# Kernel tuning notes

Measured on AMD Instinct MI355X. Metric: run time of the kernel, lower is better.

## Reference

```python
"""Hybrid decoder trunk: 4 pre-RMSNorm residual layers (YOCO-style dual path).

Layers 0..N_A-1 : chunked causal gMLP spatial-gating token mixer + causal ConvFFN.
After layer N_A-1: one shared K/V/forget-gate side computed from the residual stream.
Layers N_A..DEPTH-1 : forgetting attention (FoX) reading the shared K/V/forget-gate
                     cumulative sums, own query/output-gate projections, + ConvFFN.
Final RMSNorm.

Input  x: (BATCH, SEQ, D_MODEL) float32
Output  : (BATCH, SEQ, D_MODEL)
"""
import jax, jax.numpy as jnp
from jax import lax

D_MODEL = 2048
BATCH = 4
SEQ = 4096
DEPTH = 4

N_A = DEPTH // 2
N_B = DEPTH - N_A

CHUNK = 128
A_WIDTH = D_MODEL
A_GROUPS = 16
A_GROUP_DIM = A_WIDTH // A_GROUPS

N_HEADS = 16
HEAD_DIM = 128
ATT_WIDTH = N_HEADS * HEAD_DIM
Q_BLOCK = 128

FFN_DIM = 5632
CONV_W = 3

EPS = 1e-6


def rmsnorm(x, g):
    xf = x.astype(jnp.float32)
    r = lax.rsqrt(jnp.mean(xf * xf, axis=-1, keepdims=True) + EPS)
    return (xf * r).astype(x.dtype) * g


def chunked_gmlp(xn, w_in, v_norm, w_s, b_s, w_out):
    """u * (W_s v + b) with W_s a per-group causal (lower-triangular) CHUNK x CHUNK matrix."""
    B, S, _ = xn.shape
    z = jax.nn.gelu(xn @ w_in, approximate=False)
    u, v = jnp.split(z, 2, axis=-1)
    v = rmsnorm(v, v_norm)
    v = v.reshape(B, S // CHUNK, CHUNK, A_GROUPS, A_GROUP_DIM)
    causal = jnp.tril(jnp.ones((CHUNK, CHUNK), dtype=bool))
    w = jnp.where(causal[None], w_s, jnp.zeros_like(w_s))
    mixed = jnp.einsum('gts,bnsgc->bntgc', w, v) + b_s.T[:, :, None]
    gated = u * mixed.reshape(B, S, A_WIDTH)
    return gated @ w_out


def conv_ffn(xn, w_up, conv_w, conv_b, w_down):
    """up-projection -> causal depthwise conv (width 3) -> SiLU gate * value -> down."""
    S = xn.shape[1]
    h = xn @ w_up
    hp = jnp.pad(h, ((0, 0), (CONV_W - 1, 0), (0, 0)))
    h = sum(hp[:, k:k + S] * conv_w[k] for k in range(CONV_W)) + conv_b
    gate, val = jnp.split(h, 2, axis=-1)
    return (jax.nn.silu(gate) * val) @ w_down


def fox_shared_kv(h, kv_norm, w_kvf, b_f, k_norm):
    """Shared key side: keys (QK-normed), values, cumulative log forget gates."""
    B, S, _ = h.shape
    xn = rmsnorm(h, kv_norm)
    kvf = xn @ w_kvf
    k = kvf[..., :ATT_WIDTH].reshape(B, S, N_HEADS, HEAD_DIM)
    v = kvf[..., ATT_WIDTH:2 * ATT_WIDTH].reshape(B, S, N_HEADS, HEAD_DIM)
    f = kvf[..., 2 * ATT_WIDTH:] + b_f
    k = rmsnorm(k, k_norm).transpose(0, 2, 1, 3)
    v = v.transpose(0, 2, 1, 3)
    log_f = jax.nn.log_sigmoid(f.astype(jnp.float32))
    c = jnp.cumsum(log_f, axis=1).transpose(0, 2, 1)
    return k, v, c


def forgetting_attention(xn, w_qg, q_norm, w_out, k, v, c):
    """softmax(q.k/sqrt(d) + c[t] - c[s]) over s <= t, swept in 128-query blocks."""
    B, S, _ = xn.shape
    qg = xn @ w_qg
    q, g = jnp.split(qg, 2, axis=-1)
    q = rmsnorm(q.reshape(B, S, N_HEADS, HEAD_DIM), q_norm).transpose(0, 2, 1, 3)
    scale = HEAD_DIM ** -0.5
    outs = []
    for i in range(S // Q_BLOCK):
        lo, hi = i * Q_BLOCK, (i + 1) * Q_BLOCK
        qb = q[:, :, lo:hi]
        kb = k[:, :, :hi]
        vb = v[:, :, :hi]
        s = (jnp.einsum('bhqd,bhkd->bhqk', qb, kb).astype(jnp.float32) * scale
             + c[:, :, lo:hi, None] - c[:, :, None, :hi])
        mask = (lo + jnp.arange(Q_BLOCK))[:, None] >= jnp.arange(hi)[None, :]
        s = jnp.where(mask, s, -jnp.inf)
        p = jax.nn.softmax(s, axis=-1).astype(vb.dtype)
        outs.append(jnp.einsum('bhqk,bhkd->bhqd', p, vb))
    o = jnp.concatenate(outs, axis=2).transpose(0, 2, 1, 3).reshape(B, S, ATT_WIDTH)
    o = o * jax.nn.sigmoid(g)
    return o @ w_out


def setup_inputs(seed: int = 0) -> dict:
    key = jax.random.key(seed)
    ks = jax.random.split(key, 24)
    f32 = jnp.float32

    def nrm(k, shape, scale):
        return jax.random.normal(k, shape, f32) * scale

    def gain(k, shape):
        return 1.0 + 0.02 * jax.random.normal(k, shape, f32)

    return {
        "x": jax.random.normal(ks[0], (BATCH, SEQ, D_MODEL), f32),
        "a_norm": gain(ks[1], (N_A, D_MODEL)),
        "a_w_in": nrm(ks[2], (N_A, D_MODEL, 2 * A_WIDTH), D_MODEL ** -0.5),
        "a_v_norm": gain(ks[3], (N_A, A_WIDTH)),
        "a_w_s": nrm(ks[4], (N_A, A_GROUPS, CHUNK, CHUNK), 0.5 * CHUNK ** -0.5),
        "a_b_s": 1.0 + 0.1 * jax.random.normal(ks[5], (N_A, A_GROUPS, CHUNK), f32),
        "a_w_out": nrm(ks[6], (N_A, A_WIDTH, D_MODEL), A_WIDTH ** -0.5),
        "kv_norm": gain(ks[7], (D_MODEL,)),
        "w_kvf": nrm(ks[8], (D_MODEL, 2 * ATT_WIDTH + N_HEADS), D_MODEL ** -0.5),
        "b_f": jax.random.uniform(ks[9], (N_HEADS,), f32, 2.0, 5.0),
        "k_norm": gain(ks[10], (HEAD_DIM,)),
        "b_norm": gain(ks[11], (N_B, D_MODEL)),
        "b_w_qg": nrm(ks[12], (N_B, D_MODEL, 2 * ATT_WIDTH), D_MODEL ** -0.5),
        "q_norm": gain(ks[13], (N_B, HEAD_DIM)),
        "b_w_out": nrm(ks[14], (N_B, ATT_WIDTH, D_MODEL), ATT_WIDTH ** -0.5),
        "f_norm": gain(ks[15], (DEPTH, D_MODEL)),
        "f_w_up": nrm(ks[16], (DEPTH, D_MODEL, 2 * FFN_DIM), D_MODEL ** -0.5),
        "f_conv_w": jnp.zeros((DEPTH, CONV_W, 2 * FFN_DIM), f32).at[:, CONV_W - 1].set(1.0)
                    + nrm(ks[17], (DEPTH, CONV_W, 2 * FFN_DIM), 0.3),
        "f_conv_b": nrm(ks[18], (DEPTH, 2 * FFN_DIM), 0.01),
        "f_w_down": nrm(ks[19], (DEPTH, FFN_DIM, D_MODEL), FFN_DIM ** -0.5),
        "final_norm": gain(ks[20], (D_MODEL,)),
    }


def reference(x, a_norm, a_w_in, a_v_norm, a_w_s, a_b_s, a_w_out,
              kv_norm, w_kvf, b_f, k_norm,
              b_norm, b_w_qg, q_norm, b_w_out,
              f_norm, f_w_up, f_conv_w, f_conv_b, f_w_down, final_norm):
    h = x
    k_sh = v_sh = c_sh = None
    for l in range(DEPTH):
        if l < N_A:
            h = h + chunked_gmlp(rmsnorm(h, a_norm[l]), a_w_in[l], a_v_norm[l],
                                 a_w_s[l], a_b_s[l], a_w_out[l])
        else:
            j = l - N_A
            h = h + forgetting_attention(rmsnorm(h, b_norm[j]), b_w_qg[j], q_norm[j],
                                         b_w_out[j], k_sh, v_sh, c_sh)
        h = h + conv_ffn(rmsnorm(h, f_norm[l]), f_w_up[l], f_conv_w[l],
                         f_conv_b[l], f_w_down[l])
        if l == N_A - 1:
            k_sh, v_sh, c_sh = fox_shared_kv(h, kv_norm, w_kvf, b_f, k_norm)
    return rmsnorm(h, final_norm)
```

## Files before the change

### kernel.hip

```cpp
#include <hip/hip_runtime.h>
#include <hip/hip_cooperative_groups.h>
#include <hip/hip_bf16.h>
#include <cstdio>
#include <cstdint>
namespace cg = cooperative_groups;
__device__ __forceinline__ int opaque_tid() { int t = threadIdx.x; asm volatile("" : "+v"(t)); return t; }
namespace pg8 {
#define PG8_LAS __attribute__((address_space(3)))
typedef unsigned short bf16_t;
typedef short bf16x8 __attribute__((ext_vector_type(8)));
typedef float f32x4 __attribute__((ext_vector_type(4)));
typedef unsigned u32x4 __attribute__((ext_vector_type(4)));
constexpr int BM = 256, BK = 64, HALF = 128, HTB = HALF * BK * 2  , STAGE_BYTES = 8 * HTB, NXCD = 8, WGM = 8;

__host__ __device__ __forceinline__ int lds_byte(int r, int c) { const int st = (r >> 4) * 2 + (c >> 5), rr = r & 15, cc = c & 31, ob = rr * 64 + cc * 2; return st * 1024 + (ob ^ (((ob >> 9) & 1) << 5)); }
__host__ __device__ __forceinline__ void stage_rc(int b, int& R, int& C) { const int st = b / 1024, sb = b % 1024, swz = sb ^ (((sb >> 9) & 1) << 5); R = (st >> 1) * 16 + swz / 64; C = (st & 1) * 32 + (swz % 64) / 2; }
__host__ __device__ __forceinline__ int perm32(int rho) { const int n = rho >> 4, i = rho & 15; return 8 * (i >> 2) + 4 * n + (i & 3); }

struct Unit { int pm, pn; };
struct Gemm { const bf16_t* A; const bf16_t* Bt; int M, N, K; };

struct StaticOrder {
    int nM, nN, nwg, G, c;
    __host__ __device__ void init(int M, int N, int G_, int c_) { nM = M / BM; nN = N / BM; nwg = nM * nN; G = G_; c = c_; }
    __host__ __device__ bool next(int i, Unit& u) const {
        const long L = (long)i * G + c; if (L >= nwg) return false;
        int wgid = (int)L; { const int q = nwg / NXCD, r = nwg % NXCD, xcd = wgid % NXCD, off = wgid / NXCD; wgid = (xcd < r ? xcd * (q + 1) : r * (q + 1) + (xcd - r) * q) + off; }
        const int nig = WGM * nN, gid = wgid / nig, fm = gid * WGM, gsz = (nM - fm) < WGM ? (nM - fm) : WGM;
        u.pm = fm + ((wgid % nig) % gsz); u.pn = (wgid % nig) / gsz; return true;
    }
    __device__ __forceinline__ void a_ready(const Unit&) const {}
    __device__ __forceinline__ void done(const Unit&) const {}
};

__device__ __forceinline__ unsigned cvt_pk_bf16(float lo, float hi) { unsigned r; asm volatile("v_cvt_pk_bf16_f32 %0, %1, %2" : "=v"(r) : "v"(lo), "v"(hi)); return r; }
typedef float f32x2 __attribute__((ext_vector_type(2)));
__device__ __forceinline__ f32x2 gelu_pk(f32x2 v) {
    const f32x2 av = __builtin_elementwise_abs(v), d = av * 0.2316418882f + 1.0f;
    f32x2 t; t.x = __builtin_amdgcn_rcpf(d.x); t.y = __builtin_amdgcn_rcpf(d.y);
    f32x2 q = t * 0.5307027145f + (-0.7265760135f); q = q * t + 0.7107068705f; q = q * t + (-0.142248368f); q = q * t + 0.127414796f; q = q * t;
    const f32x2 s = (v * v) * (-0.72134752044f);
    f32x2 e; e.x = __builtin_amdgcn_exp2f(s.x); e.y = __builtin_amdgcn_exp2f(s.y);
    const f32x2 m = v * (q * e), r = v - m;
    f32x2 o; o.x = v.x < 0.f ? m.x : r.x; o.y = v.y < 0.f ? m.y : r.y; return o;
}
template <int MODE> struct EpiBf {
    static constexpr bool PERM = true, AFTER_DRAIN = false;
    bf16_t* O; int ldc; int split_pn; float* ss;
    __device__ __forceinline__ void operator()(const f32x4 (&acc)[2][2][4][2], const Unit& u, int wr, int wc, int fr, int fq) const {
        const int row0 = u.pm * BM + wr * 64 + fr, col0 = u.pn * BM + wc * 32 + 8 * fq;
        const bool up = u.pn >= split_pn;
#pragma unroll
        for (int ai = 0; ai < 2; ++ai)
#pragma unroll
            for (int m = 0; m < 4; ++m) { const int row = row0 + ai * HALF + m * 16; bf16_t* rowp = O + (size_t)row * ldc + col0; float s = 0.f;
#pragma unroll
                for (int bj = 0; bj < 2; ++bj) { f32x4 v0 = acc[ai][bj][m][0], v1 = acc[ai][bj][m][1];
                    if (MODE == 1) { f32x2 a = gelu_pk((f32x2){v0[0], v0[1]}), b = gelu_pk((f32x2){v0[2], v0[3]}), c = gelu_pk((f32x2){v1[0], v1[1]}), d = gelu_pk((f32x2){v1[2], v1[3]});
                        v0 = (f32x4){a.x, a.y, b.x, b.y}; v1 = (f32x4){c.x, c.y, d.x, d.y};
                        s += (v0[0] * v0[0] + v0[1] * v0[1]) + (v0[2] * v0[2] + v0[3] * v0[3]) + (v1[0] * v1[0] + v1[1] * v1[1]) + (v1[2] * v1[2] + v1[3] * v1[3]); }
                    if (MODE == 2) { if (up) {
#pragma unroll
                        for (int e = 0; e < 4; ++e) { v0[e] = __builtin_amdgcn_rcpf(1.0f + __builtin_amdgcn_exp2f(-1.4426950408889634f * v0[e])); v1[e] = __builtin_amdgcn_rcpf(1.0f + __builtin_amdgcn_exp2f(-1.4426950408889634f * v1[e])); } } }
                    u32x4 w; w.x = cvt_pk_bf16(v0[0], v0[1]); w.y = cvt_pk_bf16(v0[2], v0[3]); w.z = cvt_pk_bf16(v1[0], v1[1]); w.w = cvt_pk_bf16(v1[2], v1[3]);
                    *(u32x4*)(rowp + bj * HALF) = w; }
                if (MODE == 1) { if (up) { s += __shfl_xor(s, 16); s += __shfl_xor(s, 32); if (fq == 0) ss[(size_t)row * 32 + (u.pn - split_pn) * 4 + wc] = s; } } }
    }
};
struct EpiRes {
    static constexpr bool PERM = false, AFTER_DRAIN = false;
    const float* base; float* out; int ldc;
    __device__ __forceinline__ void operator()(const f32x4 (&acc)[2][2][4][2], const Unit& u, int wr, int wc, int fr, int fq) const {
        const int col0 = u.pn * BM + wc * 32 + 4 * fq;
#pragma unroll
        for (int ai = 0; ai < 2; ++ai)
#pragma unroll
            for (int m = 0; m < 4; ++m) { const size_t off = (size_t)(u.pm * BM + ai * HALF + wr * 64 + m * 16 + fr) * ldc + col0; f32x4 b[2][2];
#pragma unroll
                for (int bj = 0; bj < 2; ++bj)
#pragma unroll
                    for (int n = 0; n < 2; ++n) b[bj][n] = *(const f32x4*)(base + off + bj * HALF + n * 16);
#pragma unroll
                for (int bj = 0; bj < 2; ++bj)
#pragma unroll
                    for (int n = 0; n < 2; ++n) *(f32x4*)(out + off + bj * HALF + n * 16) = b[bj][n] + acc[ai][bj][m][n];
                if (m & 1) asm volatile("" ::: "memory"); }
    }
};
template <class Epi, class Sched, bool ALIGN_EPI = false, bool SP2 = false>
__device__ __forceinline__ void gemm_phase(PG8_LAS unsigned char* lds, const Gemm g, const Sched& S, const Epi& E) {
    const int tid = opaque_tid(), wid = __builtin_amdgcn_readfirstlane(tid >> 6), lane = tid & 63, wr = wid >> 2, wc = wid & 3, fr = lane & 15, fq = lane >> 4;
    const int K = g.K, nt = K / BK;
    unsigned voffA[2], voffB[2];
#pragma unroll
    for (int i = 0; i < 2; ++i) { int R, C; stage_rc(tid * 16 + i * 8192, R, C); const int Rb = Epi::PERM ? ((R & ~31) + perm32(R & 31)) : R;
        voffA[i] = (unsigned)(R * K + C) * 2u; voffB[i] = (unsigned)(Rb * K + C) * 2u; }
    const size_t kstep = (size_t)(BK * 2);
    const size_t hstep = (size_t)HALF * K * 2;
    const size_t tstep = 2 * hstep;
    const unsigned ldsw = (unsigned)wid * 1024u;
    const int aoff = lds_byte(wr * 64 + fr, fq * 8), boff = lds_byte(wc * 32 + fr, fq * 8);
#define PG8_SA(b, h) (((b) * 2 + (h)) * HTB)
#define PG8_SB(b, h) ((4 + (b) * 2 + (h)) * HTB)
#define PG8_STAGE(bufoff, gbase, voff) do { _Pragma("unroll") for (int _i = 0; _i < 2; ++_i) \
        __builtin_amdgcn_global_load_lds((const unsigned*)((const char*)(gbase) + (voff)[_i]), (PG8_LAS unsigned*)(lds + (bufoff) + ldsw + _i * 8192), 16, 0, 0); } while (0)
#define PG8_LDA(dst, b, h) do { _Pragma("unroll") for (int m = 0; m < 4; ++m) _Pragma("unroll") for (int k = 0; k < 2; ++k) dst[m][k] = *(const PG8_LAS bf16x8*)(lds + PG8_SA(b, h) + aoff + m * 2048 + k * 1024); } while (0)
#define PG8_LDB(dst, b, h) do { _Pragma("unroll") for (int n = 0; n < 2; ++n) _Pragma("unroll") for (int k = 0; k < 2; ++k) dst[n][k] = *(const PG8_LAS bf16x8*)(lds + PG8_SB(b, h) + boff + n * 2048 + k * 1024); } while (0)
#define PG8_MMA(ai, bj, At, Bt) do { __builtin_amdgcn_s_setprio(1); _Pragma("unroll") for (int m = 0; m < 4; ++m) _Pragma("unroll") for (int n = 0; n < 2; ++n) _Pragma("unroll") for (int k = 0; k < 2; ++k) \
        acc[ai][bj][m][n] = __builtin_amdgcn_mfma_f32_16x16x32_bf16(Bt[n][k], At[m][k], acc[ai][bj][m][n], 0, 0, 0); __builtin_amdgcn_s_setprio(0); } while (0)
#define PG8_WAIT_V(n) asm volatile("s_waitcnt vmcnt(" #n ")" ::: "memory")
#define PG8_WAIT_L(n) asm volatile("s_waitcnt lgkmcnt(" #n ")" ::: "memory")
#define PG8_BAR __builtin_amdgcn_s_barrier()
#define PG8_SCHED __builtin_amdgcn_sched_barrier(0)
    Unit cur, nxt; int ui = 0;
    if (!S.next(0, cur)) return;
    f32x4 acc[2][2][4][2];
#pragma unroll
    for (int a = 0; a < 2; ++a)
#pragma unroll
        for (int b = 0; b < 2; ++b)
#pragma unroll
            for (int m = 0; m < 4; ++m)
#pragma unroll
                for (int n = 0; n < 2; ++n) acc[a][b][m][n] = (f32x4){0.f, 0.f, 0.f, 0.f};
    bf16x8 At[4][2], B0[2][2], B1[2][2];
    const char* cA = (const char*)g.A + (size_t)cur.pm * tstep; const char* cB = (const char*)g.Bt + (size_t)cur.pn * tstep;
    S.a_ready(cur);
    if constexpr (SP2) {
        PG8_STAGE(PG8_SB(0, 0), cB, voffB); PG8_STAGE(PG8_SB(0, 1), cB + hstep, voffB); PG8_STAGE(PG8_SA(0, 0), cA, voffA); PG8_STAGE(PG8_SA(0, 1), cA + hstep, voffA);
        if (wr == 1) PG8_BAR;
        PG8_WAIT_V(2); PG8_BAR;
        PG8_STAGE(PG8_SB(1, 0), cB + kstep, voffB); PG8_STAGE(PG8_SA(1, 0), cA + kstep, voffA); PG8_STAGE(PG8_SB(1, 1), cB + hstep + kstep, voffB);
        PG8_WAIT_V(6); PG8_BAR;
    } else {
        PG8_STAGE(PG8_SB(0, 0), cB, voffB); PG8_STAGE(PG8_SA(0, 0), cA, voffA); PG8_STAGE(PG8_SB(0, 1), cB + hstep, voffB); PG8_STAGE(PG8_SA(0, 1), cA + hstep, voffA);
        if (wr == 1) PG8_BAR;
        PG8_WAIT_V(4); PG8_BAR;
        PG8_STAGE(PG8_SB(1, 0), cB + kstep, voffB); PG8_STAGE(PG8_SA(1, 0), cA + kstep, voffA); PG8_STAGE(PG8_SB(1, 1), cB + hstep + kstep, voffB);
// ... 346 lines not shown
        SwaItem itn = it; int passn = pass + 1, Ln = L;
        if (!more_pass) { passn = 0; Ln = more_item ? L + stride : L; itn = swa_decode(Ln, nqb, nx); }
        const BlockRef<bf16, bf16> nxt = last ? cur : swa_ref(itn, passn, T, seq, nh);
        causal_swa_block<bf16, bf16>(cur, nxt, seq, W, lds, S);
        if (last) break;
        cur = nxt; it = itn; pass = passn; L = Ln;
    }
}
#undef KSWZ
#undef SBAR
}
constexpr int DM = 2048, NB = 4, SEQ = 4096, MT = NB * SEQ, FF = 5632, FF2 = 2 * FF, NH = 16, HD = 128, CH = 128, NG = 16;
constexpr float EPS = 1e-6f;
constexpr int NWAVES = 8, NTHREADS = NWAVES * 64;
constexpr size_t MiB = 1u << 20;
constexpr size_t WS_VSS = 0;
constexpr size_t WS_LOGF = 1 * MiB;
constexpr size_t WS_CA = 2 * MiB;
constexpr size_t WS_WSB = 4 * MiB;
constexpr size_t WS_WF = 5 * MiB;
constexpr size_t WS_W_AIN = 6 * MiB;
constexpr size_t WS_W_AOUT = WS_W_AIN + 32 * MiB;
constexpr size_t WS_W_KV = WS_W_AOUT + 16 * MiB;
constexpr size_t WS_W_QG = WS_W_KV + 16 * MiB;
constexpr size_t WS_W_BOUT = WS_W_QG + 32 * MiB;
constexpr size_t WS_W_UP = WS_W_BOUT + 16 * MiB;
constexpr size_t WS_W_DN = WS_W_UP + 176 * MiB;
constexpr size_t WS_XN = WS_W_DN + 88 * MiB;
constexpr size_t WS_XN2 = WS_XN + 64 * MiB;
constexpr size_t WS_KV = WS_XN2 + 64 * MiB;
constexpr size_t WS_BIG = WS_KV + 128 * MiB;
constexpr size_t WS_ACT = WS_BIG + 352 * MiB;
constexpr size_t WS_SSP = WS_ACT + 176 * MiB;
constexpr size_t WS_END = WS_SSP + 2 * MiB;
constexpr int LDS_BYTES = 147456;

typedef unsigned short bf16_t;
typedef float f32x4 __attribute__((ext_vector_type(4)));
typedef unsigned u32x4 __attribute__((ext_vector_type(4)));
typedef unsigned u32x2 __attribute__((ext_vector_type(2)));
typedef short bf16x8 __attribute__((ext_vector_type(8)));
#define LAS __attribute__((address_space(3)))
__device__ __forceinline__ unsigned pk2(float lo, float hi) { return pg8::cvt_pk_bf16(lo, hi); }
__device__ __forceinline__ float bf_lo(unsigned w) { return __uint_as_float(w << 16); }
__device__ __forceinline__ float bf_hi(unsigned w) { return __uint_as_float(w & 0xffff0000u); }
__device__ __forceinline__ float wave_sum(float v) {
#pragma unroll
    for (int o = 1; o < 64; o <<= 1) v += __shfl_xor(v, o);
    return v;
}
struct Args { const float* in[21]; float* out; unsigned char* ws; };

__device__ __forceinline__ int up_row(int n) { return n < FF ? (n >> 7) * 256 + (n & 127) : ((n - FF) >> 7) * 256 + 128 + ((n - FF) & 127); }
__device__ __forceinline__ void transpose_item(const float* W, int K, int ld, int ncols, bf16_t* WT, int mode, LAS float* scr, int item, int lane) {
    const int nblk = ncols / 32, kb = item / nblk, nb = item % nblk, k0 = 64 * kb, n0 = 32 * nb;
#pragma unroll 8
    for (int i = 0; i < 32; ++i) { const int kk = 2 * i + (lane >> 5); scr[kk * 33 + (lane & 31)] = W[(size_t)(k0 + kk) * ld + n0 + (lane & 31)]; }
    asm volatile("s_waitcnt lgkmcnt(0)" ::: "memory");
    const int c = lane & 7; const int r0 = mode ? up_row(n0) : n0;
#pragma unroll
    for (int j = 0; j < 4; ++j) { const int n = (lane >> 3) + 8 * j; const LAS float* s = scr + (8 * c) * 33 + n;
        u32x4 o; o.x = pk2(s[0 * 33], s[1 * 33]); o.y = pk2(s[2 * 33], s[3 * 33]); o.z = pk2(s[4 * 33], s[5 * 33]); o.w = pk2(s[6 * 33], s[7 * 33]);
        *(u32x4*)(WT + (size_t)(r0 + n) * K + k0 + 8 * c) = o; }
    asm volatile("s_waitcnt lgkmcnt(0)" ::: "memory");
}
__device__ __forceinline__ void transpose_matrix(const float* W, int K, int ld, int ncols, bf16_t* WT, int mode, LAS float* scr, int gw, int NGW, int lane) {
    const int items = (K / 64) * (ncols / 32);
    for (int it = gw; it < items; it += NGW) transpose_item(W, K, ld, ncols, WT, mode, scr, it, lane);
}
template <bool F32OUT>
__device__ __forceinline__ void norm_rows(const float* src, const float* g, void* dst, int gw, int NGW, int lane) {
    for (int m = gw; m < MT; m += NGW) {
        const f32x4* xr = (const f32x4*)(src + (size_t)m * DM) + lane; f32x4 v[8]; float s = 0.f;
#pragma unroll
        for (int j = 0; j < 8; ++j) { v[j] = xr[64 * j]; s += (v[j].x * v[j].x + v[j].y * v[j].y) + (v[j].z * v[j].z + v[j].w * v[j].w); }
        const float r = 1.0f / sqrtf(wave_sum(s) * (1.0f / DM) + EPS);
        const f32x4* gr = (const f32x4*)g + lane;
        if constexpr (F32OUT) { f32x4* o = (f32x4*)((float*)dst + (size_t)m * DM) + lane;
#pragma unroll
            for (int j = 0; j < 8; ++j) o[64 * j] = (v[j] * r) * gr[64 * j]; }
        else { u32x2* o = (u32x2*)((bf16_t*)dst + (size_t)m * DM) + lane;
#pragma unroll
            for (int j = 0; j < 8; ++j) { const f32x4 y = (v[j] * r) * gr[64 * j]; u32x2 w; w.x = pk2(y.x, y.y); w.y = pk2(y.z, y.w); o[64 * j] = w; } }
    }
}
__device__ __forceinline__ void headnorm_rows(bf16_t* buf, int ld, const float* gain, int gw, int NGW, int lane) {
    const f32x4 g0 = *(const f32x4*)(gain + (lane & 15) * 8), g1 = *(const f32x4*)(gain + (lane & 15) * 8 + 4);
    for (int m = gw; m < MT; m += NGW) {
        u32x4* p = (u32x4*)(buf + (size_t)m * ld) + lane; u32x4 w[4];
#pragma unroll
        for (int j = 0; j < 4; ++j) w[j] = p[64 * j];
#pragma unroll
        for (int j = 0; j < 4; ++j) {
            float x[8] = {bf_lo(w[j].x), bf_hi(w[j].x), bf_lo(w[j].y), bf_hi(w[j].y), bf_lo(w[j].z), bf_hi(w[j].z), bf_lo(w[j].w), bf_hi(w[j].w)};
            float s = 0.f;
#pragma unroll
            for (int e = 0; e < 8; ++e) s += x[e] * x[e];
            s += __shfl_xor(s, 1); s += __shfl_xor(s, 2); s += __shfl_xor(s, 4); s += __shfl_xor(s, 8);
            const float r = 1.0f / sqrtf(s * (1.0f / HD) + EPS);
            u32x4 o; o.x = pk2(x[0] * r * g0.x, x[1] * r * g0.y); o.y = pk2(x[2] * r * g0.z, x[3] * r * g0.w); o.z = pk2(x[4] * r * g1.x, x[5] * r * g1.y); o.w = pk2(x[6] * r * g1.z, x[7] * r * g1.w);
            p[64 * j] = o; }
    }
}
__device__ __forceinline__ void fgate_rows(const float* h, const bf16_t* wfh, const bf16_t* wfl, const float* bf, float* logf, int gw, int NGW, int lane) {
    const int fr = lane & 15, fq = lane >> 4;
    for (int rg = gw; rg < MT / 16; rg += NGW) {
        const float* hrow = h + (size_t)(rg * 16 + fr) * DM + 8 * fq; const bf16_t* wh = wfh + fr * DM + 8 * fq; const bf16_t* wl = wfl + fr * DM + 8 * fq;
        f32x4 acc = {0.f, 0.f, 0.f, 0.f}; float ssq = 0.f;
#pragma unroll 4
        for (int ks = 0; ks < DM / 32; ++ks) {
            const f32x4 a0 = *(const f32x4*)(hrow + 32 * ks), a1 = *(const f32x4*)(hrow + 32 * ks + 4);
            ssq += (a0.x * a0.x + a0.y * a0.y) + (a0.z * a0.z + a0.w * a0.w) + (a1.x * a1.x + a1.y * a1.y) + (a1.z * a1.z + a1.w * a1.w);
            u32x4 hi; hi.x = pk2(a0.x, a0.y); hi.y = pk2(a0.z, a0.w); hi.z = pk2(a1.x, a1.y); hi.w = pk2(a1.z, a1.w);
            u32x4 lo; lo.x = pk2(a0.x - bf_lo(hi.x), a0.y - bf_hi(hi.x)); lo.y = pk2(a0.z - bf_lo(hi.y), a0.w - bf_hi(hi.y)); lo.z = pk2(a1.x - bf_lo(hi.z), a1.y - bf_hi(hi.z)); lo.w = pk2(a1.z - bf_lo(hi.w), a1.w - bf_hi(hi.w));
            const bf16x8 whv = *(const bf16x8*)(wh + 32 * ks), wlv = *(const bf16x8*)(wl + 32 * ks);
            const bf16x8 hv = __builtin_bit_cast(bf16x8, hi), lv = __builtin_bit_cast(bf16x8, lo);
            acc = __builtin_amdgcn_mfma_f32_16x16x32_bf16(whv, hv, acc, 0, 0, 0);
            acc = __builtin_amdgcn_mfma_f32_16x16x32_bf16(wlv, hv, acc, 0, 0, 0);
            acc = __builtin_amdgcn_mfma_f32_16x16x32_bf16(whv, lv, acc, 0, 0, 0);
        }
        ssq += __shfl_xor(ssq, 16); ssq += __shfl_xor(ssq, 32);
// ... 56 lines not shown
            const u32x2 uu = *(const u32x2*)(Z + row * 4096 + cw + 4 * fq);
            const float o0 = bf_lo(uu.x) * (acc[m][0] * vn[0] + bias), o1 = bf_hi(uu.x) * (acc[m][1] * vn[1] + bias), o2 = bf_lo(uu.y) * (acc[m][2] * vn[2] + bias), o3 = bf_hi(uu.y) * (acc[m][3] * vn[3] + bias);
            u32x2 w; w.x = pk2(o0, o1); w.y = pk2(o2, o3); *(u32x2*)(GATED + row * DM + cw + 4 * fq) = w; }
    }
}
__device__ __forceinline__ void conv_phase(const bf16_t* BIG, const float* cw, const float* cb, bf16_t* ACT) {
    constexpr int NQ = FF / 8, RS = 32, NTASK = NQ * (MT / RS);
    const int tid_ = opaque_tid();
    for (int T = blockIdx.x * NTHREADS + tid_; T < NTASK; T += gridDim.x * NTHREADS) {
        const int q = T % NQ, strip = T / NQ, j0 = 8 * q, pg = (q >> 4) * 256 + (q & 15) * 8, row0 = strip * RS;
        float wg[3][8], wv[3][8], bg[8], bv[8];
#pragma unroll
        for (int k = 0; k < 3; ++k)
#pragma unroll
            for (int e = 0; e < 8; ++e) { wg[k][e] = cw[(size_t)k * FF2 + j0 + e]; wv[k][e] = cw[(size_t)k * FF2 + FF + j0 + e]; }
#pragma unroll
        for (int e = 0; e < 8; ++e) { bg[e] = cb[j0 + e]; bv[e] = cb[FF + j0 + e]; }
        const bf16_t* src = BIG + (size_t)row0 * FF2 + pg; bf16_t* dst = ACT + (size_t)row0 * FF + j0;
        u32x4 g2 = {0u, 0u, 0u, 0u}, g1 = g2, v2 = g2, v1 = g2;
        if ((row0 & (SEQ - 1)) != 0) { g2 = *(const u32x4*)(src - 2 * (size_t)FF2); v2 = *(const u32x4*)(src - 2 * (size_t)FF2 + 128); g1 = *(const u32x4*)(src - (size_t)FF2); v1 = *(const u32x4*)(src - (size_t)FF2 + 128); }
        for (int i0 = 0; i0 < RS; i0 += 8) {
            u32x4 gc[8], vc[8];
#pragma unroll
            for (int i = 0; i < 8; ++i) { gc[i] = *(const u32x4*)(src + (size_t)(i0 + i) * FF2); vc[i] = *(const u32x4*)(src + (size_t)(i0 + i) * FF2 + 128); }
#pragma unroll
            for (int i = 0; i < 8; ++i) { u32x4 o;
#pragma unroll
                for (int p = 0; p < 4; ++p) {
                    const float ga = wg[0][2 * p] * bf_lo(g2[p]) + wg[1][2 * p] * bf_lo(g1[p]) + wg[2][2 * p] * bf_lo(gc[i][p]) + bg[2 * p];
                    const float gb = wg[0][2 * p + 1] * bf_hi(g2[p]) + wg[1][2 * p + 1] * bf_hi(g1[p]) + wg[2][2 * p + 1] * bf_hi(gc[i][p]) + bg[2 * p + 1];
                    const float va = wv[0][2 * p] * bf_lo(v2[p]) + wv[1][2 * p] * bf_lo(v1[p]) + wv[2][2 * p] * bf_lo(vc[i][p]) + bv[2 * p];
                    const float vb = wv[0][2 * p + 1] * bf_hi(v2[p]) + wv[1][2 * p + 1] * bf_hi(v1[p]) + wv[2][2 * p + 1] * bf_hi(vc[i][p]) + bv[2 * p + 1];
                    const float sa = ga * __builtin_amdgcn_rcpf(1.0f + __builtin_amdgcn_exp2f(-1.4426950408889634f * ga)), sb = gb * __builtin_amdgcn_rcpf(1.0f + __builtin_amdgcn_exp2f(-1.4426950408889634f * gb));
                    o[p] = pk2(sa * va, sb * vb); }
                *(u32x4*)(dst + (size_t)(i0 + i) * FF) = o; g2 = g1; g1 = gc[i]; v2 = v1; v1 = vc[i]; }
        }
    }
}

typedef const Args __attribute__((address_space(4))) CArgs;
__device__ __forceinline__ CArgs* kargs() { CArgs* p = (CArgs*)__builtin_amdgcn_kernarg_segment_ptr(); asm volatile("" : "+s"(p)); return p; }
#define PTRS \
    CArgs* ap_ = kargs(); unsigned char* ws = ap_->ws; float* h = ap_->out; (void)ws; (void)h; \
    const float* x = ap_->in[0]; const float* a_norm = ap_->in[1]; const float* a_w_in = ap_->in[2]; const float* a_v_norm = ap_->in[3]; const float* a_w_s = ap_->in[4]; const float* a_b_s = ap_->in[5]; \
    const float* a_w_out = ap_->in[6]; const float* kv_norm = ap_->in[7]; const float* w_kvf = ap_->in[8]; const float* b_f = ap_->in[9]; const float* k_norm = ap_->in[10]; const float* b_norm = ap_->in[11]; \
    const float* b_w_qg = ap_->in[12]; const float* q_norm = ap_->in[13]; const float* b_w_out = ap_->in[14]; const float* f_norm = ap_->in[15]; const float* f_w_up = ap_->in[16]; const float* f_conv_w = ap_->in[17]; \
    const float* f_conv_b = ap_->in[18]; const float* f_w_down = ap_->in[19]; const float* final_norm = ap_->in[20]; \
    (void)x; (void)a_norm; (void)a_w_in; (void)a_v_norm; (void)a_w_s; (void)a_b_s; (void)a_w_out; (void)kv_norm; (void)w_kvf; (void)b_f; (void)k_norm; (void)b_norm; (void)b_w_qg; (void)q_norm; (void)b_w_out; \
    (void)f_norm; (void)f_w_up; (void)f_conv_w; (void)f_conv_b; (void)f_w_down; (void)final_norm; \
    float* VSS = (float*)(ws + WS_SSP); float* LOGF = (float*)(ws + WS_LOGF); unsigned long long* CA = (unsigned long long*)(ws + WS_CA); \
    bf16_t* WSB = (bf16_t*)(ws + WS_WSB); bf16_t* WFH = (bf16_t*)(ws + WS_WF); bf16_t* WFL = WFH + 16 * DM; \
    bf16_t* W_AIN = (bf16_t*)(ws + WS_W_AIN); bf16_t* W_AOUT = (bf16_t*)(ws + WS_W_AOUT); bf16_t* W_KV = (bf16_t*)(ws + WS_W_KV); bf16_t* W_QG = (bf16_t*)(ws + WS_W_QG); \
    bf16_t* W_BOUT = (bf16_t*)(ws + WS_W_BOUT); bf16_t* W_UP = (bf16_t*)(ws + WS_W_UP); bf16_t* W_DN = (bf16_t*)(ws + WS_W_DN); \
    bf16_t* XN = (bf16_t*)(ws + WS_XN); bf16_t* XN2 = (bf16_t*)(ws + WS_XN2); bf16_t* KVB = (bf16_t*)(ws + WS_KV); bf16_t* BIG = (bf16_t*)(ws + WS_BIG); bf16_t* ACT = (bf16_t*)(ws + WS_ACT); \
    (void)VSS; (void)LOGF; (void)CA; (void)WSB; (void)WFH; (void)WFL; (void)W_AIN; (void)W_AOUT; (void)W_KV; (void)W_QG; (void)W_BOUT; (void)W_UP; (void)W_DN; (void)XN; (void)XN2; (void)KVB; (void)BIG; (void)ACT;
#define GEMM_PHASE(EPI, Aptr, Bptr, NN, KK, ...) do { pg8::Gemm g_{Aptr, Bptr, MT, NN, KK}; pg8::StaticOrder S_; S_.init(MT, NN, G, (int)blockIdx.x); EPI E_{__VA_ARGS__}; \
    pg8::gemm_phase<EPI, pg8::StaticOrder, true, true>(ldsp, g_, S_, E_); } while (0)

__global__ void __launch_bounds__(NTHREADS, 2) fwd_megakernel(Args a) {
    extern __shared__ __attribute__((aligned(16))) unsigned char lds[];
    cg::grid_group grid = cg::this_grid();
#define GSYNC() do { asm volatile("s_waitcnt vmcnt(0)" ::: "memory"); grid.sync(); } while (0)
    const int wave = __builtin_amdgcn_readfirstlane(threadIdx.x >> 6);
    const int G = gridDim.x, gw = blockIdx.x * NWAVES + wave, NGW = G * NWAVES;
    LAS unsigned char* ldsp = (LAS unsigned char*)lds;

    {
        PTRS
        const int tid = opaque_tid(), lane = tid & 63;
        const int gt = blockIdx.x * NTHREADS + tid, NGT = G * NTHREADS;
        for (int i = gt; i < 2 * NG * CH * CH / 8; i += NGT) {
            const int e0 = i * 8, s0 = e0 & 127, t = (e0 >> 7) & 127; const f32x4 w0 = *(const f32x4*)(a_w_s + e0), w1 = *(const f32x4*)(a_w_s + e0 + 4);
            float y[8] = {w0.x, w0.y, w0.z, w0.w, w1.x, w1.y, w1.z, w1.w};
#pragma unroll
            for (int e = 0; e < 8; ++e) if (s0 + e > t) y[e] = 0.f;
            u32x4 o; o.x = pk2(y[0], y[1]); o.y = pk2(y[2], y[3]); o.z = pk2(y[4], y[5]); o.w = pk2(y[6], y[7]); *(u32x4*)(WSB + e0) = o; }
        for (int i = gt; i < 16 * DM; i += NGT) { const int n = i / DM, k = i % DM; const float w = kv_norm[k] * w_kvf[(size_t)k * 4112 + 4096 + n];
            const unsigned hi = pk2(w, 0.f) & 0xffffu; WFH[i] = (bf16_t)hi; WFL[i] = (bf16_t)(pk2(w - bf_lo(hi), 0.f) & 0xffffu); }
        LAS float* scr = (LAS float*)(ldsp + wave * 16384);
        for (int l = 0; l < 2; ++l) {
            transpose_matrix(a_w_in + (size_t)l * DM * 4096, DM, 4096, 4096, W_AIN + (size_t)l * 4096 * DM, 0, scr, gw, NGW, lane);
            transpose_matrix(a_w_out + (size_t)l * DM * DM, DM, DM, DM, W_AOUT + (size_t)l * DM * DM, 0, scr, gw, NGW, lane);
            transpose_matrix(b_w_qg + (size_t)l * DM * 4096, DM, 4096, 4096, W_QG + (size_t)l * 4096 * DM, 0, scr, gw, NGW, lane);
            transpose_matrix(b_w_out + (size_t)l * DM * DM, DM, DM, DM, W_BOUT + (size_t)l * DM * DM, 0, scr, gw, NGW, lane);
        }
        transpose_matrix(w_kvf, DM, 4112, 4096, W_KV, 0, scr, gw, NGW, lane);
        for (int l = 0; l < 4; ++l) {
            transpose_matrix(f_w_up + (size_t)l * DM * FF2, DM, FF2, FF2, W_UP + (size_t)l * FF2 * DM, 1, scr, gw, NGW, lane);
            transpose_matrix(f_w_down + (size_t)l * FF * DM, FF, DM, DM, W_DN + (size_t)l * DM * FF, 0, scr, gw, NGW, lane);
        }
        norm_rows<false>(x, a_norm, XN, gw, NGW, lane);
    }
    GSYNC();

    for (int l = 0; l < 4; ++l) {
        if (l < 2) {
            { PTRS GEMM_PHASE(pg8::EpiBf<1>, XN, W_AIN + (size_t)l * 4096 * DM, 4096, DM, BIG, 4096, 8, VSS); }
            GSYNC();
            { PTRS const int lane = opaque_tid() & 63;
              spatial_phase(ldsp, BIG, VSS, WSB + (size_t)l * NG * CH * CH, a_v_norm + (size_t)l * DM, a_b_s + (size_t)l * NG * CH, ACT, wave, lane); }
            GSYNC();
        } else {
            const int j = l - 2;
            { PTRS GEMM_PHASE(pg8::EpiBf<2>, XN2, W_QG + (size_t)j * 4096 * DM, 4096, DM, BIG, 4096, 8, nullptr); }
            GSYNC();
            { PTRS const int lane = opaque_tid() & 63;
              headnorm_rows(BIG, 4096, q_norm + (size_t)j * HD, gw, NGW, lane);
              if (j == 0) headnorm_rows(KVB, 4096, k_norm, gw, NGW, lane); }
            GSYNC();
            { PTRS att::AttnT T{(const att::bf16*)BIG, (const att::bf16*)KVB, (const att::bf16*)(KVB + 2048), (att::bf16*)ACT, BIG + 2048, CA};
              att::attn_phase((char*)lds, T, NB, NH, SEQ); }
            GSYNC();
        }
        { PTRS const bf16_t* Wt = l < 2 ? W_AOUT + (size_t)l * DM * DM : W_BOUT + (size_t)(l - 2) * DM * DM;
          GEMM_PHASE(pg8::EpiRes, ACT, Wt, DM, DM, l == 0 ? x : (const float*)h, h, DM); }
        GSYNC();
        { PTRS const int lane = opaque_tid() & 63; norm_rows<false>(h, f_norm + (size_t)l * DM, XN, gw, NGW, lane); }
        GSYNC();
        { PTRS GEMM_PHASE(pg8::EpiBf<0>, XN, W_UP + (size_t)l * FF2 * DM, FF2, DM, BIG, FF2, 1 << 30, nullptr); }
        GSYNC();
        { PTRS conv_phase(BIG, f_conv_w + (size_t)l * 3 * FF2, f_conv_b + (size_t)l * FF2, ACT); }
        GSYNC();
        { PTRS GEMM_PHASE(pg8::EpiRes, ACT, W_DN + (size_t)l * DM * FF, DM, FF, h, h, DM); }
        GSYNC();
        if (l == 0) { PTRS const int lane = opaque_tid() & 63; norm_rows<false>(h, a_norm + DM, XN, gw, NGW, lane); }
        else if (l == 1) {
            { PTRS const int lane = opaque_tid() & 63;
              norm_rows<false>(h, kv_norm, XN, gw, NGW, lane);
              norm_rows<false>(h, b_norm, XN2, gw, NGW, lane);
              fgate_rows(h, WFH, WFL, b_f, LOGF, gw, NGW, lane); }
            GSYNC();
            { PTRS const int lane = opaque_tid() & 63;
              if (blockIdx.x < 8) scan_seq(LOGF, CA, blockIdx.x * 8 + wave, lane);
              GEMM_PHASE(pg8::EpiBf<0>, XN, W_KV, 4096, DM, KVB, 4096, 1 << 30, nullptr); }
        }
        else if (l == 2) { PTRS const int lane = opaque_tid() & 63; norm_rows<false>(h, b_norm + DM, XN2, gw, NGW, lane); }
        else { PTRS const int lane = opaque_tid() & 63; norm_rows<true>(h, final_norm, h, gw, NGW, lane); }
        if (l < 3) GSYNC();
    }
}

extern "C" void kernel_launch(void* const* d_in, const int* in_sizes, int n_in, void* d_out, int out_size, void* d_ws, size_t ws_size, hipStream_t stream) {
    static int grid = 0;
    if (grid == 0) {
        if (n_in != 21 || out_size != MT * DM || ws_size < WS_END) { fprintf(stderr, "kernel_launch: unexpected shapes (n_in %d out %d ws %zu, need ws >= %zu)\n", n_in, out_size, ws_size, (size_t)WS_END); grid = -1; return; }
        int dev = 0, cus = 0, per_cu = 0;
        (void)hipGetDevice(&dev); (void)hipDeviceGetAttribute(&cus, hipDeviceAttributeMultiprocessorCount, dev);
        (void)hipFuncSetAttribute((const void*)fwd_megakernel, hipFuncAttributeMaxDynamicSharedMemorySize, LDS_BYTES);
        (void)hipOccupancyMaxActiveBlocksPerMultiprocessor(&per_cu, (const void*)fwd_megakernel, NTHREADS, LDS_BYTES);
        if (per_cu < 1) { fprintf(stderr, "kernel_launch: occupancy query says %d blocks per CU\n", per_cu); per_cu = 1; }
        grid = cus * 1;
        (void)hipGetLastError();
    }
    if (grid < 0) return;
    Args a{};
    for (int i = 0; i < 21; ++i) a.in[i] = (const float*)d_in[i];
    a.out = (float*)d_out; a.ws = (unsigned char*)d_ws;
    void* args[] = {&a};
    hipError_t e = hipLaunchCooperativeKernel((const void*)fwd_megakernel, dim3(grid), dim3(NTHREADS), args, LDS_BYTES, stream);
    if (e != hipSuccess) fprintf(stderr, "cooperative launch failed: %s (grid %d)\n", hipGetErrorString(e), grid);
}
```

Baseline: 8.766 ms.

## Fold RMSNorm into GEMM epilogues and weight prep, drop separate norm phases

Each pre-norm gain vector is folded into the transposed bf16 weights at prep time. The residual epilogue now writes a bf16 copy of h plus per-row partial sums of squares, so downstream GEMMs consume raw bf16 h and apply the 1/rms row scale in their epilogue. This removes the standalone norm_rows passes and several grid-wide syncs per layer, and merges the KV projection into the layer-2 QG phase. The weight transpose is reworked into one flattened work loop over 64x64 tiles. In exchange, the gain is rounded to bf16 together with the weight and normalisation is applied after the matmul, which changes numerics slightly, and each epilogue pays extra loads and reductions for the row scale.

```diff
diff --git a/kernel.hip b/kernel.hip
--- a/kernel.hip
+++ b/kernel.hip
@@ -44,18 +44,27 @@
     const f32x2 m = v * (q * e), r = v - m;
     f32x2 o; o.x = v.x < 0.f ? m.x : r.x; o.y = v.y < 0.f ? m.y : r.y; return o;
 }
-template <int MODE> struct EpiBf {
+constexpr float RS_INV = 1.0f / 2048.0f, RS_EPS = 1e-6f;
+template <int MODE, bool RSCALE> struct EpiBf {
     static constexpr bool PERM = true, AFTER_DRAIN = false;
-    bf16_t* O; int ldc; int split_pn; float* ss;
+    bf16_t* O; int ldc; int split_pn; float* ss; const float* rs;
     __device__ __forceinline__ void operator()(const f32x4 (&acc)[2][2][4][2], const Unit& u, int wr, int wc, int fr, int fq) const {
         const int row0 = u.pm * BM + wr * 64 + fr, col0 = u.pn * BM + wc * 32 + 8 * fq;
         const bool up = u.pn >= split_pn;
+        float rr[2][4];
 #pragma unroll
         for (int ai = 0; ai < 2; ++ai)
 #pragma unroll
+            for (int m = 0; m < 4; ++m) { rr[ai][m] = 1.f;
+                if (RSCALE) { const f32x4* p = (const f32x4*)(rs + (size_t)(row0 + ai * HALF + m * 16) * 32 + fq * 8); const f32x4 a = p[0], b = p[1];
+                    float t = ((a[0] + a[1]) + (a[2] + a[3])) + ((b[0] + b[1]) + (b[2] + b[3])); t += __shfl_xor(t, 16); t += __shfl_xor(t, 32); rr[ai][m] = 1.0f / sqrtf(t * RS_INV + RS_EPS); } }
+#pragma unroll
+        for (int ai = 0; ai < 2; ++ai)
+#pragma unroll
             for (int m = 0; m < 4; ++m) { const int row = row0 + ai * HALF + m * 16; bf16_t* rowp = O + (size_t)row * ldc + col0; float s = 0.f;
 #pragma unroll
                 for (int bj = 0; bj < 2; ++bj) { f32x4 v0 = acc[ai][bj][m][0], v1 = acc[ai][bj][m][1];
+                    if (RSCALE) { v0 = v0 * rr[ai][m]; v1 = v1 * rr[ai][m]; }
                     if (MODE == 1) { f32x2 a = gelu_pk((f32x2){v0[0], v0[1]}), b = gelu_pk((f32x2){v0[2], v0[3]}), c = gelu_pk((f32x2){v1[0], v1[1]}), d = gelu_pk((f32x2){v1[2], v1[3]});
                         v0 = (f32x4){a.x, a.y, b.x, b.y}; v1 = (f32x4){c.x, c.y, d.x, d.y};
                         s += (v0[0] * v0[0] + v0[1] * v0[1]) + (v0[2] * v0[2] + v0[3] * v0[3]) + (v1[0] * v1[0] + v1[1] * v1[1]) + (v1[2] * v1[2] + v1[3] * v1[3]); }
@@ -68,22 +77,25 @@
     }
 };
 struct EpiRes {
-    static constexpr bool PERM = false, AFTER_DRAIN = false;
-    const float* base; float* out; int ldc;
+    static constexpr bool PERM = true, AFTER_DRAIN = false;
+    const float* base; float* out; bf16_t* hb; float* rss; int ldc;
     __device__ __forceinline__ void operator()(const f32x4 (&acc)[2][2][4][2], const Unit& u, int wr, int wc, int fr, int fq) const {
-        const int col0 = u.pn * BM + wc * 32 + 4 * fq;
+        const int row0 = u.pm * BM + wr * 64 + fr, col0 = u.pn * BM + wc * 32 + 8 * fq;
 #pragma unroll
         for (int ai = 0; ai < 2; ++ai)
 #pragma unroll
-            for (int m = 0; m < 4; ++m) { const size_t off = (size_t)(u.pm * BM + ai * HALF + wr * 64 + m * 16 + fr) * ldc + col0; f32x4 b[2][2];
+            for (int m = 0; m < 4; ++m) { const int row = row0 + ai * HALF + m * 16; const size_t off = (size_t)row * ldc + col0; f32x4 b[2][2]; float s = 0.f;
 #pragma unroll
                 for (int bj = 0; bj < 2; ++bj)
 #pragma unroll
-                    for (int n = 0; n < 2; ++n) b[bj][n] = *(const f32x4*)(base + off + bj * HALF + n * 16);
-#pragma unroll
-                for (int bj = 0; bj < 2; ++bj)
-#pragma unroll
-                    for (int n = 0; n < 2; ++n) *(f32x4*)(out + off + bj * HALF + n * 16) = b[bj][n] + acc[ai][bj][m][n];
+                    for (int n = 0; n < 2; ++n) b[bj][n] = *(const f32x4*)(base + off + bj * HALF + n * 4);
+#pragma unroll
+                for (int bj = 0; bj < 2; ++bj) { const f32x4 o0 = b[bj][0] + acc[ai][bj][m][0], o1 = b[bj][1] + acc[ai][bj][m][1];
+                    *(f32x4*)(out + off + bj * HALF) = o0; *(f32x4*)(out + off + bj * HALF + 4) = o1;
+                    u32x4 w; w.x = cvt_pk_bf16(o0[0], o0[1]); w.y = cvt_pk_bf16(o0[2], o0[3]); w.z = cvt_pk_bf16(o1[0], o1[1]); w.w = cvt_pk_bf16(o1[2], o1[3]);
+                    *(u32x4*)(hb + off + bj * HALF) = w;
+                    s += ((o0[0] * o0[0] + o0[1] * o0[1]) + (o0[2] * o0[2] + o0[3] * o0[3])) + ((o1[0] * o1[0] + o1[1] * o1[1]) + (o1[2] * o1[2] + o1[3] * o1[3])); }
+                s += __shfl_xor(s, 16); s += __shfl_xor(s, 32); if (fq == 0) rss[(size_t)row * 32 + u.pn * 4 + wc] = s;
                 if (m & 1) asm volatile("" ::: "memory"); }
     }
 };
@@ -536,21 +548,21 @@
 struct Args { const float* in[21]; float* out; unsigned char* ws; };
 
 __device__ __forceinline__ int up_row(int n) { return n < FF ? (n >> 7) * 256 + (n & 127) : ((n - FF) >> 7) * 256 + 128 + ((n - FF) & 127); }
-__device__ __forceinline__ void transpose_item(const float* W, int K, int ld, int ncols, bf16_t* WT, int mode, LAS float* scr, int item, int lane) {
-    const int nblk = ncols / 32, kb = item / nblk, nb = item % nblk, k0 = 64 * kb, n0 = 32 * nb;
-#pragma unroll 8
-    for (int i = 0; i < 32; ++i) { const int kk = 2 * i + (lane >> 5); scr[kk * 33 + (lane & 31)] = W[(size_t)(k0 + kk) * ld + n0 + (lane & 31)]; }
+constexpr int TR_LDS_PER_WAVE = 64 * 65 * 4;
+__device__ __forceinline__ void transpose_item(const float* W, int K, int ld, int ncols, const float* gk, bf16_t* WT, int mode, LAS float* scr, int item, int lane) {
+    const int nblk = ncols / 64, kb = item / nblk, nb = item % nblk, k0 = 64 * kb, n0 = 64 * nb, kr = lane >> 4, n4 = (lane & 15) * 4;
+    f32x4 v[16];
+#pragma unroll
+    for (int i = 0; i < 16; ++i) v[i] = *(const f32x4*)(W + (size_t)(k0 + 4 * i + kr) * ld + n0 + n4);
+#pragma unroll
+    for (int i = 0; i < 16; ++i) { const int kk = 4 * i + kr; const float g = gk ? gk[k0 + kk] : 1.f; LAS float* d = scr + kk * 65 + n4; d[0] = v[i].x * g; d[1] = v[i].y * g; d[2] = v[i].z * g; d[3] = v[i].w * g; }
     asm volatile("s_waitcnt lgkmcnt(0)" ::: "memory");
     const int c = lane & 7; const int r0 = mode ? up_row(n0) : n0;
 #pragma unroll
-    for (int j = 0; j < 4; ++j) { const int n = (lane >> 3) + 8 * j; const LAS float* s = scr + (8 * c) * 33 + n;
-        u32x4 o; o.x = pk2(s[0 * 33], s[1 * 33]); o.y = pk2(s[2 * 33], s[3 * 33]); o.z = pk2(s[4 * 33], s[5 * 33]); o.w = pk2(s[6 * 33], s[7 * 33]);
+    for (int j = 0; j < 8; ++j) { const int n = (lane >> 3) + 8 * j; const LAS float* p = scr + (8 * c) * 65 + n;
+        u32x4 o; o.x = pk2(p[0 * 65], p[1 * 65]); o.y = pk2(p[2 * 65], p[3 * 65]); o.z = pk2(p[4 * 65], p[5 * 65]); o.w = pk2(p[6 * 65], p[7 * 65]);
         *(u32x4*)(WT + (size_t)(r0 + n) * K + k0 + 8 * c) = o; }
     asm volatile("s_waitcnt lgkmcnt(0)" ::: "memory");
-}
-__device__ __forceinline__ void transpose_matrix(const float* W, int K, int ld, int ncols, bf16_t* WT, int mode, LAS float* scr, int gw, int NGW, int lane) {
-    const int items = (K / 64) * (ncols / 32);
-    for (int it = gw; it < items; it += NGW) transpose_item(W, K, ld, ncols, WT, mode, scr, it, lane);
 }
 template <bool F32OUT>
 __device__ __forceinline__ void norm_rows(const float* src, const float* g, void* dst, int gw, int NGW, int lane) {
@@ -713,8 +725,9 @@
     bf16_t* WSB = (bf16_t*)(ws + WS_WSB); bf16_t* WFH = (bf16_t*)(ws + WS_WF); bf16_t* WFL = WFH + 16 * DM; \
     bf16_t* W_AIN = (bf16_t*)(ws + WS_W_AIN); bf16_t* W_AOUT = (bf16_t*)(ws + WS_W_AOUT); bf16_t* W_KV = (bf16_t*)(ws + WS_W_KV); bf16_t* W_QG = (bf16_t*)(ws + WS_W_QG); \
     bf16_t* W_BOUT = (bf16_t*)(ws + WS_W_BOUT); bf16_t* W_UP = (bf16_t*)(ws + WS_W_UP); bf16_t* W_DN = (bf16_t*)(ws + WS_W_DN); \
-    bf16_t* XN = (bf16_t*)(ws + WS_XN); bf16_t* XN2 = (bf16_t*)(ws + WS_XN2); bf16_t* KVB = (bf16_t*)(ws + WS_KV); bf16_t* BIG = (bf16_t*)(ws + WS_BIG); bf16_t* ACT = (bf16_t*)(ws + WS_ACT); \
-    (void)VSS; (void)LOGF; (void)CA; (void)WSB; (void)WFH; (void)WFL; (void)W_AIN; (void)W_AOUT; (void)W_KV; (void)W_QG; (void)W_BOUT; (void)W_UP; (void)W_DN; (void)XN; (void)XN2; (void)KVB; (void)BIG; (void)ACT;
+    bf16_t* HB = (bf16_t*)(ws + WS_XN); float* RSS = (float*)(ws + WS_XN2); bf16_t* KVB = (bf16_t*)(ws + WS_KV); bf16_t* BIG = (bf16_t*)(ws + WS_BIG); bf16_t* ACT = (bf16_t*)(ws + WS_ACT); \
+    (void)VSS; (void)LOGF; (void)CA; (void)WSB; (void)WFH; (void)WFL; (void)W_AIN; (void)W_AOUT; (void)W_KV; (void)W_QG; (void)W_BOUT; (void)W_UP; (void)W_DN; (void)HB; (void)RSS; (void)KVB; (void)BIG; (void)ACT;
+typedef pg8::EpiBf<1, true> EPI_A1; typedef pg8::EpiBf<0, true> EPI_KV; typedef pg8::EpiBf<2, true> EPI_QG; typedef pg8::EpiBf<0, true> EPI_UP;
 #define GEMM_PHASE(EPI, Aptr, Bptr, NN, KK, ...) do { pg8::Gemm g_{Aptr, Bptr, MT, NN, KK}; pg8::StaticOrder S_; S_.init(MT, NN, G, (int)blockIdx.x); EPI E_{__VA_ARGS__}; \
     pg8::gemm_phase<EPI, pg8::StaticOrder, true, true>(ldsp, g_, S_, E_); } while (0)
 
@@ -738,67 +751,59 @@
             u32x4 o; o.x = pk2(y[0], y[1]); o.y = pk2(y[2], y[3]); o.z = pk2(y[4], y[5]); o.w = pk2(y[6], y[7]); *(u32x4*)(WSB + e0) = o; }
         for (int i = gt; i < 16 * DM; i += NGT) { const int n = i / DM, k = i % DM; const float w = kv_norm[k] * w_kvf[(size_t)k * 4112 + 4096 + n];
             const unsigned hi = pk2(w, 0.f) & 0xffffu; WFH[i] = (bf16_t)hi; WFL[i] = (bf16_t)(pk2(w - bf_lo(hi), 0.f) & 0xffffu); }
-        LAS float* scr = (LAS float*)(ldsp + wave * 16384);
-        for (int l = 0; l < 2; ++l) {
-            transpose_matrix(a_w_in + (size_t)l * DM * 4096, DM, 4096, 4096, W_AIN + (size_t)l * 4096 * DM, 0, scr, gw, NGW, lane);
-            transpose_matrix(a_w_out + (size_t)l * DM * DM, DM, DM, DM, W_AOUT + (size_t)l * DM * DM, 0, scr, gw, NGW, lane);
-            transpose_matrix(b_w_qg + (size_t)l * DM * 4096, DM, 4096, 4096, W_QG + (size_t)l * 4096 * DM, 0, scr, gw, NGW, lane);
-            transpose_matrix(b_w_out + (size_t)l * DM * DM, DM, DM, DM, W_BOUT + (size_t)l * DM * DM, 0, scr, gw, NGW, lane);
+        LAS float* scr = (LAS float*)(ldsp + wave * TR_LDS_PER_WAVE);
+        for (int it = gw; it < 48128; it += NGW) {
+            int r = it, K = DM, ld, ncols, mode = 0; const float* W; const float* g = nullptr; bf16_t* WT;
+            if (r < 4096) { const int l = r >> 11; r &= 2047; W = a_w_in + (size_t)l * DM * 4096; g = a_norm + l * DM; WT = W_AIN + (size_t)l * 4096 * DM; ld = 4096; ncols = 4096; }
+            else if ((r -= 4096) < 2048) { const int l = r >> 10; r &= 1023; W = a_w_out + (size_t)l * DM * DM; WT = W_AOUT + (size_t)l * DM * DM; ld = DM; ncols = DM; }
+            else if ((r -= 2048) < 2048) { W = w_kvf; g = kv_norm; WT = W_KV; ld = 4112; ncols = 4096; }
+            else if ((r -= 2048) < 4096) { const int l = r >> 11; r &= 2047; W = b_w_qg + (size_t)l * DM * 4096; g = b_norm + l * DM; WT = W_QG + (size_t)l * 4096 * DM; ld = 4096; ncols = 4096; }
+            else if ((r -= 4096) < 2048) { const int l = r >> 10; r &= 1023; W = b_w_out + (size_t)l * DM * DM; WT = W_BOUT + (size_t)l * DM * DM; ld = DM; ncols = DM; }
+            else if ((r -= 2048) < 22528) { const int l = r / 5632; r -= l * 5632; W = f_w_up + (size_t)l * DM * FF2; g = f_norm + l * DM; WT = W_UP + (size_t)l * FF2 * DM; ld = FF2; ncols = FF2; mode = 1; }
+            else { r -= 22528; const int l = r / 2816; r -= l * 2816; W = f_w_down + (size_t)l * FF * DM; WT = W_DN + (size_t)l * DM * FF; K = FF; ld = DM; ncols = DM; }
+            transpose_item(W, K, ld, ncols, g, WT, mode, scr, r, lane);
         }
-        transpose_matrix(w_kvf, DM, 4112, 4096, W_KV, 0, scr, gw, NGW, lane);
-        for (int l = 0; l < 4; ++l) {
-            transpose_matrix(f_w_up + (size_t)l * DM * FF2, DM, FF2, FF2, W_UP + (size_t)l * FF2 * DM, 1, scr, gw, NGW, lane);
-            transpose_matrix(f_w_down + (size_t)l * FF * DM, FF, DM, DM, W_DN + (size_t)l * DM * FF, 0, scr, gw, NGW, lane);
+        for (int m = gw; m < MT; m += NGW) {
+            const f32x4* xr = (const f32x4*)(x + (size_t)m * DM) + lane; u32x2* o = (u32x2*)(HB + (size_t)m * DM) + lane; float sq = 0.f;
+#pragma unroll
+            for (int j = 0; j < 8; ++j) { const f32x4 v = xr[64 * j]; sq += (v.x * v.x + v.y * v.y) + (v.z * v.z + v.w * v.w); u32x2 w; w.x = pk2(v.x, v.y); w.y = pk2(v.z, v.w); o[64 * j] = w; }
+            sq = wave_sum(sq); if (lane < 32) RSS[(size_t)m * 32 + lane] = lane == 0 ? sq : 0.f;
         }
-        norm_rows<false>(x, a_norm, XN, gw, NGW, lane);
     }
     GSYNC();
 
     for (int l = 0; l < 4; ++l) {
         if (l < 2) {
-            { PTRS GEMM_PHASE(pg8::EpiBf<1>, XN, W_AIN + (size_t)l * 4096 * DM, 4096, DM, BIG, 4096, 8, VSS); }
+            { PTRS GEMM_PHASE(EPI_A1, HB, W_AIN + (size_t)l * 4096 * DM, 4096, DM, BIG, 4096, 8, VSS, RSS); }
             GSYNC();
             { PTRS const int lane = opaque_tid() & 63;
               spatial_phase(ldsp, BIG, VSS, WSB + (size_t)l * NG * CH * CH, a_v_norm + (size_t)l * DM, a_b_s + (size_t)l * NG * CH, ACT, wave, lane); }
             GSYNC();
         } else {
             const int j = l - 2;
-            { PTRS GEMM_PHASE(pg8::EpiBf<2>, XN2, W_QG + (size_t)j * 4096 * DM, 4096, DM, BIG, 4096, 8, nullptr); }
+            if (j == 0) { PTRS const int lane = opaque_tid() & 63; fgate_rows(h, WFH, WFL, b_f, LOGF, gw, NGW, lane);
+                          GEMM_PHASE(EPI_KV, HB, W_KV, 4096, DM, KVB, 4096, 1 << 30, nullptr, RSS); }
+            { PTRS GEMM_PHASE(EPI_QG, HB, W_QG + (size_t)j * 4096 * DM, 4096, DM, BIG, 4096, 8, nullptr, RSS); }
             GSYNC();
             { PTRS const int lane = opaque_tid() & 63;
-              headnorm_rows(BIG, 4096, q_norm + (size_t)j * HD, gw, NGW, lane);
-              if (j == 0) headnorm_rows(KVB, 4096, k_norm, gw, NGW, lane); }
+              if (j == 0) { if (blockIdx.x < 8) scan_seq(LOGF, CA, blockIdx.x * 8 + wave, lane); headnorm_rows(KVB, 4096, k_norm, gw, NGW, lane); }
+              headnorm_rows(BIG, 4096, q_norm + (size_t)j * HD, gw, NGW, lane); }
             GSYNC();
             { PTRS att::AttnT T{(const att::bf16*)BIG, (const att::bf16*)KVB, (const att::bf16*)(KVB + 2048), (att::bf16*)ACT, BIG + 2048, CA};
               att::attn_phase((char*)lds, T, NB, NH, SEQ); }
             GSYNC();
         }
         { PTRS const bf16_t* Wt = l < 2 ? W_AOUT + (size_t)l * DM * DM : W_BOUT + (size_t)(l - 2) * DM * DM;
-          GEMM_PHASE(pg8::EpiRes, ACT, Wt, DM, DM, l == 0 ? x : (const float*)h, h, DM); }
+          GEMM_PHASE(pg8::EpiRes, ACT, Wt, DM, DM, l == 0 ? x : (const float*)h, h, HB, RSS, DM); }
         GSYNC();
-        { PTRS const int lane = opaque_tid() & 63; norm_rows<false>(h, f_norm + (size_t)l * DM, XN, gw, NGW, lane); }
-        GSYNC();
-        { PTRS GEMM_PHASE(pg8::EpiBf<0>, XN, W_UP + (size_t)l * FF2 * DM, FF2, DM, BIG, FF2, 1 << 30, nullptr); }
+        { PTRS GEMM_PHASE(EPI_UP, HB, W_UP + (size_t)l * FF2 * DM, FF2, DM, BIG, FF2, 1 << 30, nullptr, RSS); }
         GSYNC();
         { PTRS conv_phase(BIG, f_conv_w + (size_t)l * 3 * FF2, f_conv_b + (size_t)l * FF2, ACT); }
         GSYNC();
-        { PTRS GEMM_PHASE(pg8::EpiRes, ACT, W_DN + (size_t)l * DM * FF, DM, FF, h, h, DM); }
+        { PTRS GEMM_PHASE(pg8::EpiRes, ACT, W_DN + (size_t)l * DM * FF, DM, FF, h, h, HB, RSS, DM); }
         GSYNC();
-        if (l == 0) { PTRS const int lane = opaque_tid() & 63; norm_rows<false>(h, a_norm + DM, XN, gw, NGW, lane); }
-        else if (l == 1) {
-            { PTRS const int lane = opaque_tid() & 63;
-              norm_rows<false>(h, kv_norm, XN, gw, NGW, lane);
-              norm_rows<false>(h, b_norm, XN2, gw, NGW, lane);
-              fgate_rows(h, WFH, WFL, b_f, LOGF, gw, NGW, lane); }
-            GSYNC();
-            { PTRS const int lane = opaque_tid() & 63;
-              if (blockIdx.x < 8) scan_seq(LOGF, CA, blockIdx.x * 8 + wave, lane);
-              GEMM_PHASE(pg8::EpiBf<0>, XN, W_KV, 4096, DM, KVB, 4096, 1 << 30, nullptr); }
-        }
-        else if (l == 2) { PTRS const int lane = opaque_tid() & 63; norm_rows<false>(h, b_norm + DM, XN2, gw, NGW, lane); }
-        else { PTRS const int lane = opaque_tid() & 63; norm_rows<true>(h, final_norm, h, gw, NGW, lane); }
-        if (l < 3) GSYNC();
-    }
+    }
+    { PTRS const int lane = opaque_tid() & 63; norm_rows<true>(h, final_norm, h, gw, NGW, lane); }
 }
 
 extern "C" void kernel_launch(void* const* d_in, const int* in_sizes, int n_in, void* d_out, int out_size, void* d_ws, size_t ws_size, hipStream_t stream) {
```

Measured after the change: 8.721 ms. About the same (-0.5%).
